# Optimization experiments

Hardware: AMD Instinct MI355X
Metric: run time of the kernel (lower is better)

## Reference

```python
import math
import jax, jax.numpy as jnp
from jax import lax

D_MODEL = 1024
BATCH = 4
SEQ = 8192
DEPTH = 2

GRID_W = 64
CTX_LEN = 256
Q_BLOCK = 128
ROPE_BASE = 10000.0
LN_EPS = 1e-6
RMS_EPS = 1e-6
DN_ALPHA = (2 * DEPTH) ** 0.25
DN_BETA = (8 * DEPTH) ** -0.25
FOURIER_GROUPS = 4
FOURIER_GROUP_DIM = D_MODEL // 8
FOURIER_WIDTH = FOURIER_GROUPS * FOURIER_GROUP_DIM
MLA_HEADS = 8
MLA_Q_LORA = D_MODEL // 4
MLA_KV_LORA = D_MODEL // 4
MLA_NOPE = 64
MLA_ROPE = 32
MLA_V = 64
MLA_SCALE = (MLA_NOPE + MLA_ROPE) ** -0.5
MLA_IN_WIDTH = FOURIER_WIDTH + MLA_Q_LORA + MLA_KV_LORA + MLA_ROPE
DIFF_HEADS = 8
DIFF_HEAD_DIM = 64
DIFF_QK_WIDTH = DIFF_HEADS * 2 * DIFF_HEAD_DIM
DIFF_V_WIDTH = DIFF_HEADS * 2 * DIFF_HEAD_DIM
DIFF_SCALE = DIFF_HEAD_DIM ** -0.5
FF_HIDDEN = int(math.ceil(8 * D_MODEL / 3 / 256)) * 256


def layer_norm(x, g=None, b=None):
    xf = x.astype(jnp.float32)
    mu = jnp.mean(xf, axis=-1, keepdims=True)
    var = jnp.mean(jnp.square(xf - mu), axis=-1, keepdims=True)
    y = (xf - mu) * lax.rsqrt(var + LN_EPS)
    if g is not None:
        y = y * g.astype(jnp.float32) + b.astype(jnp.float32)
    return y.astype(x.dtype)


def rms_norm(x, g):
    xf = x.astype(jnp.float32)
    y = xf * lax.rsqrt(jnp.mean(jnp.square(xf), axis=-1, keepdims=True) + RMS_EPS) * g.astype(jnp.float32)
    return y.astype(x.dtype)


def axial_rope(x, rows, cols):
    quarter = x.shape[-1] // 4
    inv = 1.0 / (ROPE_BASE ** (jnp.arange(quarter, dtype=jnp.float32) / quarter))
    bshape = (x.shape[1],) + (1,) * (x.ndim - 3) + (quarter,)
    xf = x.astype(jnp.float32)
    outs = []
    for pos, xh in ((rows, xf[..., :2 * quarter]), (cols, xf[..., 2 * quarter:])):
        ang = (pos.astype(jnp.float32)[:, None] * inv).reshape(bshape)
        cos, sin = jnp.cos(ang), jnp.sin(ang)
        x1, x2 = xh[..., :quarter], xh[..., quarter:]
        outs += [x1 * cos - x2 * sin, x1 * sin + x2 * cos]
    return jnp.concatenate(outs, axis=-1).astype(x.dtype)


def to_blocks(a):
    b, s = a.shape[0], a.shape[1]
    return jnp.moveaxis(a.reshape((b, s // Q_BLOCK, Q_BLOCK) + a.shape[2:]), 1, 0)


def from_blocks(o):
    nb, b, blk = o.shape[0], o.shape[1], o.shape[2]
    return jnp.moveaxis(o, 0, 1).reshape((b, nb * blk) + o.shape[3:])


def fourier_mix(u):
    b, n, _ = u.shape
    z = u.astype(jnp.float32).reshape(b, n, FOURIER_GROUPS, FOURIER_GROUP_DIM)
    z = jnp.fft.fft2(z, axes=(1, 3), norm='ortho').real
    return z.reshape(b, n, FOURIER_WIDTH).astype(u.dtype)


def mla_attend(qn, qr, kn, kr, v):
    s = jnp.einsum('bqhd,bkhd->bhqk', qn, kn) + jnp.einsum('bqhr,bkr->bhqk', qr, kr)
    p = jax.nn.softmax(s.astype(jnp.float32) * MLA_SCALE, axis=-1).astype(v.dtype)
    return jnp.einsum('bhqk,bkhd->bqhd', p, v)


def diff_attend(q, k, v, lam):
    s = jnp.einsum('bqhcd,bkhcd->bhcqk', q, k).astype(jnp.float32) * DIFF_SCALE
    p = jax.nn.softmax(s, axis=-1)
    a = (p[:, :, 0] - lam * p[:, :, 1]).astype(v.dtype)
    return jnp.einsum('bhqk,bkhe->bqhe', a, v)


def swiglu(h, w_gate, w_up, w_down):
    return (jax.nn.silu(h @ w_gate) * (h @ w_up)) @ w_down


def mixer_fourier_mla(h, hc, rows, cols, w_in, q_norm, w_uq, kv_norm, w_ukv, w_out, need_ctx):
    def project(z):
        b, n, _ = z.shape
        u = z @ w_in
        o1 = FOURIER_WIDTH
        o2 = o1 + MLA_Q_LORA
        o3 = o2 + MLA_KV_LORA
        f, cq, ckv, kr = u[..., :o1], u[..., o1:o2], u[..., o2:o3], u[..., o3:]
        q = (rms_norm(cq, q_norm) @ w_uq).reshape(b, n, MLA_HEADS, MLA_NOPE + MLA_ROPE)
        kv = (rms_norm(ckv, kv_norm) @ w_ukv).reshape(b, n, MLA_HEADS, MLA_NOPE + MLA_V)
        return f, q[..., :MLA_NOPE], q[..., MLA_NOPE:], kv[..., :MLA_NOPE], kv[..., MLA_NOPE:], kr

    b, s, _ = h.shape
    f, qn, qr, kn, v, kr = project(h)
    qr = axial_rope(qr, rows, cols)
    kr = axial_rope(kr, rows, cols)
    fc, qnc, qrc, knc, vc, krc = project(hc)
    kn_all = jnp.concatenate([knc, kn], axis=1)
    kr_all = jnp.concatenate([krc, kr], axis=1)
    v_all = jnp.concatenate([vc, v], axis=1)
    att = from_blocks(lax.map(lambda qb: mla_attend(qb[0], qb[1], kn_all, kr_all, v_all),
                              (to_blocks(qn), to_blocks(qr))))
    y = jnp.concatenate([fourier_mix(f), att.reshape(b, s, MLA_HEADS * MLA_V)], axis=-1) @ w_out
    yc = None
    if need_ctx:
        attc = mla_attend(qnc, qrc, knc, krc, vc)
        yc = jnp.concatenate([fourier_mix(fc), attc.reshape(b, hc.shape[1], MLA_HEADS * MLA_V)], axis=-1) @ w_out
    return y, yc


def mixer_diff(h, hc, rows, cols, w_in, lambda_q1, lambda_k1, lambda_q2, lambda_k2, subln, w_out,
               lambda_init, need_ctx):
    def project(z):
        b, n, _ = z.shape
        u = z @ w_in
        q = u[..., :DIFF_QK_WIDTH].reshape(b, n, DIFF_HEADS, 2, DIFF_HEAD_DIM)
        k = u[..., DIFF_QK_WIDTH:2 * DIFF_QK_WIDTH].reshape(b, n, DIFF_HEADS, 2, DIFF_HEAD_DIM)
        v = u[..., 2 * DIFF_QK_WIDTH:].reshape(b, n, DIFF_HEADS, 2 * DIFF_HEAD_DIM)
        return q, k, v

    def finish(o):
        b, n = o.shape[0], o.shape[1]
        o = rms_norm(o, subln) * (1.0 - lambda_init)
        return o.reshape(b, n, DIFF_V_WIDTH) @ w_out

    f32 = jnp.float32
    lam = (jnp.exp(jnp.sum(lambda_q1.astype(f32) * lambda_k1.astype(f32)))
           - jnp.exp(jnp.sum(lambda_q2.astype(f32) * lambda_k2.astype(f32))) + lambda_init)
    q, k, v = project(h)
    q = axial_rope(q, rows, cols)
    k = axial_rope(k, rows, cols)
    qc, kc, vc = project(hc)
    k_all = jnp.concatenate([kc, k], axis=1)
    v_all = jnp.concatenate([vc, v], axis=1)
    att = from_blocks(lax.map(lambda qb: diff_attend(qb, k_all, v_all, lam), to_blocks(q)))
    y = finish(att)
    yc = finish(diff_attend(qc, kc, vc, lam)) if need_ctx else None
    return y, yc


def setup_inputs(seed: int = 0) -> dict:
    key = jax.random.key(seed)
    ks = iter(jax.random.split(key, 48))

    def nrm(shape, scale):
        return jax.random.normal(next(ks), shape, jnp.float32) * scale

    def gain(n):
        return 1.0 + nrm((n,), 0.02)

    d = D_MODEL
    inp = {}
    inp['x'] = nrm((BATCH, SEQ, d), 1.0)
    inp['c'] = nrm((BATCH, d), 1.0)
    inp['ctx'] = nrm((BATCH, CTX_LEN, d), 1.0)
    inp['c_ctx'] = nrm((d,), 1.0)
    inp['l0_w_mod'] = nrm((d, 6 * d), 0.5 * d ** -0.5)
    inp['l0_b_mod'] = nrm((6 * d,), 0.02)
    inp['l0_w_in'] = nrm((d, MLA_IN_WIDTH), d ** -0.5)
    inp['l0_q_norm'] = gain(MLA_Q_LORA)
    inp['l0_w_uq'] = nrm((MLA_Q_LORA, MLA_HEADS * (MLA_NOPE + MLA_ROPE)), MLA_Q_LORA ** -0.5)
    inp['l0_kv_norm'] = gain(MLA_KV_LORA)
    inp['l0_w_ukv'] = nrm((MLA_KV_LORA, MLA_HEADS * (MLA_NOPE + MLA_V)), MLA_KV_LORA ** -0.5)
    inp['l0_w_out'] = nrm((FOURIER_WIDTH + MLA_HEADS * MLA_V, d), DN_BETA * (FOURIER_WIDTH + MLA_HEADS * MLA_V) ** -0.5)
    inp['l0_ln1_g'] = gain(d)
    inp['l0_ln1_b'] = nrm((d,), 0.02)
    inp['l0_w_gate'] = nrm((d, FF_HIDDEN), d ** -0.5)
    inp['l0_w_up'] = nrm((d, FF_HIDDEN), d ** -0.5)
    inp['l0_w_down'] = nrm((FF_HIDDEN, d), DN_BETA * FF_HIDDEN ** -0.5)
    inp['l0_ln2_g'] = gain(d)
    inp['l0_ln2_b'] = nrm((d,), 0.02)
    inp['l1_w_mod'] = nrm((d, 6 * d), 0.5 * d ** -0.5)
    inp['l1_b_mod'] = nrm((6 * d,), 0.02)
    inp['l1_w_in'] = nrm((d, 2 * DIFF_QK_WIDTH + DIFF_V_WIDTH), d ** -0.5)
    inp['l1_lambda_q1'] = nrm((DIFF_HEAD_DIM,), 0.1)
    inp['l1_lambda_k1'] = nrm((DIFF_HEAD_DIM,), 0.1)
    inp['l1_lambda_q2'] = nrm((DIFF_HEAD_DIM,), 0.1)
    inp['l1_lambda_k2'] = nrm((DIFF_HEAD_DIM,), 0.1)
    inp['l1_subln'] = gain(2 * DIFF_HEAD_DIM)
    inp['l1_w_out'] = nrm((DIFF_V_WIDTH, d), DN_BETA * DIFF_V_WIDTH ** -0.5)
    inp['l1_ln1_g'] = gain(d)
    inp['l1_ln1_b'] = nrm((d,), 0.02)
    inp['l1_w_gate'] = nrm((d, FF_HIDDEN), d ** -0.5)
    inp['l1_w_up'] = nrm((d, FF_HIDDEN), d ** -0.5)
    inp['l1_w_down'] = nrm((FF_HIDDEN, d), DN_BETA * FF_HIDDEN ** -0.5)
    inp['l1_ln2_g'] = gain(d)
    inp['l1_ln2_b'] = nrm((d,), 0.02)
    return inp


def reference(x, c, ctx, c_ctx,
              l0_w_mod, l0_b_mod, l0_w_in, l0_q_norm, l0_w_uq, l0_kv_norm, l0_w_ukv, l0_w_out,
              l0_ln1_g, l0_ln1_b, l0_w_gate, l0_w_up, l0_w_down, l0_ln2_g, l0_ln2_b,
              l1_w_mod, l1_b_mod, l1_w_in, l1_lambda_q1, l1_lambda_k1, l1_lambda_q2, l1_lambda_k2,
              l1_subln, l1_w_out, l1_ln1_g, l1_ln1_b, l1_w_gate, l1_w_up, l1_w_down, l1_ln2_g, l1_ln2_b):
    s = x.shape[1]
    ROWS = s // GRID_W
    rows = jnp.repeat(jnp.arange(ROWS, dtype=jnp.int32), GRID_W)
    cols = jnp.tile(jnp.arange(GRID_W, dtype=jnp.int32), ROWS)

    layers = [
        dict(w_mod=l0_w_mod, b_mod=l0_b_mod, ln1_g=l0_ln1_g, ln1_b=l0_ln1_b, w_gate=l0_w_gate,
             w_up=l0_w_up, w_down=l0_w_down, ln2_g=l0_ln2_g, ln2_b=l0_ln2_b,
             mix=(l0_w_in, l0_q_norm, l0_w_uq, l0_kv_norm, l0_w_ukv, l0_w_out)),
        dict(w_mod=l1_w_mod, b_mod=l1_b_mod, ln1_g=l1_ln1_g, ln1_b=l1_ln1_b, w_gate=l1_w_gate,
             w_up=l1_w_up, w_down=l1_w_down, ln2_g=l1_ln2_g, ln2_b=l1_ln2_b,
             mix=(l1_w_in, l1_lambda_q1, l1_lambda_k1, l1_lambda_q2, l1_lambda_k2, l1_subln, l1_w_out)),
    ]

    xc = ctx
    for i in range(DEPTH):
        p = layers[i]
        need_ctx = i < DEPTH - 1
        sh1, sc1, g1, sh2, sc2, g2 = jnp.split(jax.nn.silu(c)[:, None, :] @ p['w_mod'] + p['b_mod'], 6, axis=-1)
        csh1, csc1, cg1, csh2, csc2, cg2 = jnp.split(jax.nn.silu(c_ctx) @ p['w_mod'] + p['b_mod'], 6, axis=-1)
        h = layer_norm(x) * (1.0 + sc1) + sh1
        hc = layer_norm(xc) * (1.0 + csc1) + csh1
        if i % 2 == 0:
            y, yc = mixer_fourier_mla(h, hc, rows, cols, *p['mix'], need_ctx)
        else:
            lambda_init = 0.8 - 0.6 * math.exp(-0.3 * i)
            y, yc = mixer_diff(h, hc, rows, cols, *p['mix'], lambda_init, need_ctx)
        x = layer_norm(DN_ALPHA * x + g1 * y, p['ln1_g'], p['ln1_b'])
        h = layer_norm(x) * (1.0 + sc2) + sh2
        x = layer_norm(DN_ALPHA * x + g2 * swiglu(h, p['w_gate'], p['w_up'], p['w_down']), p['ln2_g'], p['ln2_b'])
        if need_ctx:
            xc = layer_norm(DN_ALPHA * xc + cg1 * yc, p['ln1_g'], p['ln1_b'])
# ... rest of the reference not shown
```

## Files before the change

### kernel.hip

```cpp
#include <hip/hip_runtime.h>
#include <hip/hip_cooperative_groups.h>
#include <cstdio>
#include <cstdint>
namespace cg = cooperative_groups;

#ifndef MK_MULTI
#define MK_MULTI 0
#endif

#define DI __device__ __forceinline__
#define LAS __attribute__((address_space(3)))
typedef unsigned short bf16_t;
typedef short bf16x8 __attribute__((ext_vector_type(8)));
typedef float f32x4 __attribute__((ext_vector_type(4)));
typedef float f32x2 __attribute__((ext_vector_type(2)));
typedef float f32x16 __attribute__((ext_vector_type(16)));
typedef unsigned u32x4 __attribute__((ext_vector_type(4)));
typedef unsigned u32x2 __attribute__((ext_vector_type(2)));
typedef __bf16 bf16x2_t __attribute__((ext_vector_type(2)));

constexpr int DM = 1024, NB = 4, SEQ = 8192, CTX = 256, TPB = SEQ + CTX  , ROWS = NB * TPB  , FF = 2816;
constexpr int NRT = ROWS / 256;
constexpr float LN_EPS = 1e-6f, RMS_EPS = 1e-6f;
constexpr float DN_ALPHA = 1.41421356237f;
constexpr float LOG2E = 1.4426950408889634f;
constexpr float MLA_QSCALE = 0.10206207261596577f * LOG2E;
constexpr float DIFF_QSCALE = 0.125f * LOG2E;
constexpr float LAMBDA_INIT = 0.35550906f;

constexpr size_t MiB = 1u << 20;
constexpr size_t WS_MOD = 0;
constexpr size_t WS_TAB16 = 256 * 1024;
constexpr size_t WS_TAB8 = WS_TAB16 + 16384;
constexpr size_t WS_BAR = 512 * 1024;
constexpr size_t WS_XC = 1 * MiB;
constexpr size_t WS_W = 5 * MiB;
constexpr size_t W_IN0 = WS_W;
constexpr size_t W_UQ = W_IN0 + 1280 * 1024 * 2;
constexpr size_t W_KN = W_UQ + 768 * 256 * 2;
constexpr size_t W_V0 = W_KN + 512 * 256 * 2;
constexpr size_t W_OUT0 = W_V0 + 512 * 256 * 2;
constexpr size_t W_GU0 = W_OUT0 + 1024 * 1024 * 2;
constexpr size_t W_D0 = W_GU0 + 5632 * 1024 * 2;
constexpr size_t W_QK1 = W_D0 + 1024 * 2816 * 2;
constexpr size_t W_V1 = W_QK1 + 2048 * 1024 * 2;
constexpr size_t W_OUT1 = W_V1 + 1024 * 1024 * 2;
constexpr size_t W_GU1 = W_OUT1 + 1024 * 1024 * 2;
constexpr size_t W_D1 = W_GU1 + 5632 * 1024 * 2;
constexpr size_t W_DC = W_D1 + 1024 * 2816 * 2;
constexpr size_t W_D256 = W_DC + 256 * 128 * 2;
constexpr size_t W_END = W_D256 + 256 * 512 * 2;
static_assert(W_END <= 56 * MiB, "weights region");
constexpr size_t WS_DN = 56 * MiB;
constexpr size_t WS_R2 = 184 * MiB;
constexpr size_t WS_R3 = 250 * MiB;
constexpr size_t WS_R4 = WS_R3 + (size_t)ROWS * 1280 * 2;
constexpr size_t WS_CQN = WS_R4, WS_CKVN = WS_R4 + (size_t)ROWS * 256 * 2;
constexpr size_t WS_R5 = WS_R4 + (size_t)ROWS * 512 * 2;
constexpr size_t WS_Q = WS_R5;
constexpr size_t WS_KN = WS_Q + (size_t)ROWS * 768 * 2;
constexpr size_t WS_KR = WS_KN + (size_t)ROWS * 512 * 2;
constexpr size_t WS_VT0 = WS_KR + (size_t)ROWS * 32 * 2;
constexpr size_t WS_END = WS_VT0 + (size_t)512 * ROWS * 2;
constexpr size_t WS_Y0 = WS_R5;
constexpr size_t WS_PS = WS_R3 + (size_t)ROWS * DM * 2;
static_assert(WS_PS + (size_t)4 * 4096 * 512 * 2 <= WS_R4, "ps");
constexpr size_t WS_VT1 = WS_R3 + (size_t)ROWS * 2048 * 2;
static_assert(WS_END <= 512 * MiB, "workspace");
static_assert(WS_VT1 + (size_t)1024 * ROWS * 2 <= WS_END, "vt1");
static_assert(WS_R3 + (size_t)ROWS * FF * 2 <= WS_END, "hid");

DI int otid() { int t = threadIdx.x; asm volatile("" : "+v"(t)); return t; }
DI float wave_sum(float v) {
#pragma unroll
    for (int o = 1; o < 64; o <<= 1) v += __shfl_xor(v, o);
    return v;
}
DI unsigned cvtpk(float lo, float hi) { f32x2 v = {lo, hi}; bf16x2_t b = __builtin_convertvector(v, bf16x2_t); return __builtin_bit_cast(unsigned, b); }
DI float bf2f(unsigned short b) { return __uint_as_float(((unsigned)b) << 16); }
DI float bflo(unsigned w) { return __uint_as_float(w << 16); }
DI float bfhi(unsigned w) { return __uint_as_float(w & 0xffff0000u); }

namespace pg8 {
constexpr int BM = 256, BK = 64, HALF = 128, HTB = HALF * BK * 2, STAGE_BYTES = 8 * HTB, NXCD = 8, WGM = 8;
__host__ __device__ __forceinline__ int lds_byte(int r, int c) { const int st = (r >> 4) * 2 + (c >> 5), rr = r & 15, cc = c & 31, ob = rr * 64 + cc * 2; return st * 1024 + (ob ^ (((ob >> 9) & 1) << 5)); }
__host__ __device__ __forceinline__ void stage_rc(int b, int& R, int& C) { const int st = b / 1024, sb = b % 1024, swz = sb ^ (((sb >> 9) & 1) << 5); R = (st >> 1) * 16 + swz / 64; C = (st & 1) * 32 + (swz % 64) / 2; }
// ... 373 lines not shown
DI void transpose_item(const float* W, int K, int N, int job, unsigned char* ws, LAS float* scr, int item, int lane) {
    const int nblk = N / 32, kb = item / nblk, nb = item % nblk, k0 = 64 * kb, n0 = 32 * nb;
#pragma unroll 8
    for (int i = 0; i < 32; ++i) { const int kk = 2 * i + (lane >> 5); scr[kk * 33 + (lane & 31)] = W[(size_t)(k0 + kk) * N + n0 + (lane & 31)]; }
    asm volatile("s_waitcnt lgkmcnt(0)" ::: "memory");
    const int c = lane & 7;
#pragma unroll
    for (int j = 0; j < 4; ++j) { const int n = (lane >> 3) + 8 * j; const LAS float* s = scr + (8 * c) * 33 + n;
        u32x4 o; o.x = cvtpk(s[0 * 33], s[1 * 33]); o.y = cvtpk(s[2 * 33], s[3 * 33]); o.z = cvtpk(s[4 * 33], s[5 * 33]); o.w = cvtpk(s[6 * 33], s[7 * 33]);
        bf16_t* dst = tr_dst(job, n0 + n, ws); *(u32x4*)(dst + k0 + 8 * c) = o; }
    asm volatile("s_waitcnt lgkmcnt(0)" ::: "memory");
}

DI void prologue(const Args& a, LAS unsigned char* lds) {
    unsigned char* ws = a.ws;
    const int tid = otid(), lane = tid & 63, wave = tid >> 6;
    const int G = gridDim.x, gw = blockIdx.x * 8 + wave, NGW = G * 8;
    const long gt = (long)blockIdx.x * 512 + tid, NGT = (long)G * 512;
    {
        LAS float* scr = (LAS float*)(lds + wave * 16384);
        const int jin[12] = {I0_WIN, I0_WUQ, I0_WUKV, I0_WOUT, I0_WG, I0_WU, I0_WD, I1_WIN, I1_WOUT, I1_WG, I1_WU, I1_WD};
        const int jK[12] = {1024, 256, 256, 1024, 1024, 1024, 2816, 1024, 1024, 1024, 1024, 2816};
        const int jN[12] = {1056, 768, 1024, 1024, 2816, 2816, 1024, 3072, 1024, 2816, 2816, 1024};
        int base = 0;
#pragma unroll
        for (int j = 0; j < 12; ++j) { const int items = (jK[j] / 64) * (jN[j] / 32);
            for (int it = gw; it < items; it += NGW) transpose_item(a.in[jin[j]], jK[j], jN[j], j, ws, scr, it, lane);
            base += items; }
        u32x4 z = {0u, 0u, 0u, 0u};
        for (long i = gt; i < (1280 - 1056) * 1024 / 8; i += NGT) ((u32x4*)((bf16_t*)(ws + W_IN0) + (size_t)1056 * 1024))[i] = z;
    }
    {
        const float sc = 0.011048543456039806f;
        for (long i = gt; i < (long)4096 * 2048; i += NGT) { const int k = (int)(i >> 11), c8 = (int)(i & 2047) * 8; const int part = c8 >> 13, n0 = c8 & 8191; float v[8];
#pragma unroll
            for (int e = 0; e < 8; ++e) { const float ph = (float)((k * (n0 + e)) & 8191) * (1.0f / 8192.0f); v[e] = (part ? __builtin_amdgcn_sinf(ph) : __builtin_amdgcn_cosf(ph)) * sc; }
            u32x4 o; o.x = cvtpk(v[0], v[1]); o.y = cvtpk(v[2], v[3]); o.z = cvtpk(v[4], v[5]); o.w = cvtpk(v[6], v[7]);
            *(u32x4*)((bf16_t*)(ws + WS_DN) + (size_t)k * 16384 + c8) = o; }
        for (long i = gt; i < 256 * 512; i += NGT) { const int k = (int)(i >> 9), c = (int)(i & 511), part = c >> 8, n = c & 255; const float ph = (float)((k * n) & 255) * (1.0f / 256.0f);
            const float v = (part ? __builtin_amdgcn_sinf(ph) : __builtin_amdgcn_cosf(ph)) * 0.0625f; ((bf16_t*)(ws + W_D256))[i] = (bf16_t)(cvtpk(v, 0.f) & 0xffffu); }
        for (long i = gt; i < 256 * 128; i += NGT) { const int rr = (int)(i >> 7), c = (int)(i & 127), part = rr >> 7, l = rr & 127; const float ph = (float)((l * c) & 127) * (1.0f / 128.0f);
            const float v = (part ? -__builtin_amdgcn_sinf(ph) : __builtin_amdgcn_cosf(ph)) * 0.08838834764831845f; ((bf16_t*)(ws + W_DC))[i] = (bf16_t)(cvtpk(v, 0.f) & 0xffffu); }
        for (long i = gt; i < 128 * 16; i += NGT) { const int pos = (int)(i >> 4), f = (int)(i & 15); const float inv = 1.0f / powf(10000.0f, (float)f / 16.0f); const float ang = (float)pos * inv;
            ((f32x2*)(ws + WS_TAB16))[i] = (f32x2){cosf(ang), sinf(ang)}; }
        for (long i = gt; i < 128 * 8; i += NGT) { const int pos = (int)(i >> 3), f = (int)(i & 7); const float inv = 1.0f / powf(10000.0f, (float)f / 8.0f); const float ang = (float)pos * inv;
            ((f32x2*)(ws + WS_TAB8))[i] = (f32x2){cosf(ang), sinf(ang)}; }
    }
    {
        LAS float* red = (LAS float*)lds;
        for (int it = blockIdx.x; it < 2 * 96; it += G) {
            __syncthreads();
            const int layer = it / 96, n = (it % 96) * 64 + lane; const float* w = a.in[layer ? I1_WMOD : I0_WMOD]; const float* bm = a.in[layer ? I1_BMOD : I0_BMOD];
            float acc[5] = {0.f, 0.f, 0.f, 0.f, 0.f};
            for (int kk = 0; kk < 128; ++kk) { const int k = wave * 128 + kk; const float wv = w[(size_t)k * 6144 + n];
#pragma unroll
                for (int cls = 0; cls < 5; ++cls) { const float cv = cls < 4 ? a.in[I_C][cls * 1024 + k] : a.in[I_CCTX][k]; const float sl = cv / (1.0f + __expf(-cv)); acc[cls] += sl * wv; } }
#pragma unroll
            for (int cls = 0; cls < 5; ++cls) red[(wave * 5 + cls) * 64 + lane] = acc[cls];
            __syncthreads();
            if (tid < 320) { const int cls = tid >> 6, l = tid & 63; float s = 0.f;
#pragma unroll
                for (int w8 = 0; w8 < 8; ++w8) s += red[(w8 * 5 + cls) * 64 + l];
                const int nn = (it % 96) * 64 + l; ((float*)(ws + WS_MOD))[(size_t)(layer * 5 + cls) * 6144 + nn] = s + bm[nn]; }
        }
        __syncthreads();
    }
}

struct RowPass {
    const float* xl; const float* xc;
    float* ol; float* oc;
// ... 31 lines not shown
#pragma unroll
        for (int jj = 0; jj < 4; ++jj) { const int c0 = 4 * lane + 256 * jj; const f32x4 g = *(const f32x4*)(P.lng + c0), bb = *(const f32x4*)(P.lnb + c0); v[jj] = (v[jj] - mean) * rstd * g + bb; }
        if (xd) {
#pragma unroll
            for (int jj = 0; jj < 4; ++jj) *(f32x4*)(xd + xoff + 4 * lane + 256 * jj) = v[jj];
        }
    }
    if (P.H) {
        float mean, rstd; ln_stats(v, mean, rstd);
        const float* sc = P.mod2 + (size_t)cls * 6144 + P.sc_off; const float* sh = P.mod2 + (size_t)cls * 6144 + P.sh_off;
#pragma unroll
        for (int jj = 0; jj < 4; ++jj) { const int c0 = 4 * lane + 256 * jj; const f32x4 s1 = *(const f32x4*)(sc + c0), s0 = *(const f32x4*)(sh + c0);
            const f32x4 hh = (v[jj] - mean) * rstd * (s1 + 1.0f) + s0; u32x2 w; w.x = cvtpk(hh[0], hh[1]); w.y = cvtpk(hh[2], hh[3]);
            *(u32x2*)(P.H + (size_t)m * DM + c0) = w; }
    }
}
DI void p3_row(const Args& a, int m, int lane) {
    unsigned char* ws = a.ws; const bf16_t* U = (const bf16_t*)(ws + WS_R3) + (size_t)m * 1280;
    const u32x2 qw = *(const u32x2*)(U + 512 + 4 * lane), kw = *(const u32x2*)(U + 768 + 4 * lane);
    float q[4] = {bflo(qw.x), bfhi(qw.x), bflo(qw.y), bfhi(qw.y)}, k[4] = {bflo(kw.x), bfhi(kw.x), bflo(kw.y), bfhi(kw.y)};
    const float qs = wave_sum(q[0] * q[0] + q[1] * q[1] + q[2] * q[2] + q[3] * q[3]), ks = wave_sum(k[0] * k[0] + k[1] * k[1] + k[2] * k[2] + k[3] * k[3]);
    const float qr = 1.0f / sqrtf(qs * (1.0f / 256.0f) + RMS_EPS), kr_ = 1.0f / sqrtf(ks * (1.0f / 256.0f) + RMS_EPS);
    const f32x4 qg = *(const f32x4*)(a.in[I0_QN] + 4 * lane), kg = *(const f32x4*)(a.in[I0_KVN] + 4 * lane);
    u32x2 w; w.x = cvtpk(q[0] * qr * qg[0], q[1] * qr * qg[1]); w.y = cvtpk(q[2] * qr * qg[2], q[3] * qr * qg[3]);
    *(u32x2*)((bf16_t*)(ws + WS_CQN) + (size_t)m * 256 + 4 * lane) = w;
    w.x = cvtpk(k[0] * kr_ * kg[0], k[1] * kr_ * kg[1]); w.y = cvtpk(k[2] * kr_ * kg[2], k[3] * kr_ * kg[3]);
    *(u32x2*)((bf16_t*)(ws + WS_CKVN) + (size_t)m * 256 + 4 * lane) = w;
    const int d = lane & 31, t = d >> 3, f = d & 7; const float val = bf2f(U[1024 + d]); const float par = __shfl_xor(val, 8);
    const int j = m % TPB, tt = j - CTX; float outv = val;
    if (tt >= 0) { const int pos = (t < 2) ? (tt >> 6) : (tt & 63); const f32x2 cs = ((const f32x2*)(ws + WS_TAB8))[pos * 8 + f];
        outv = (t & 1) ? (par * cs[1] + val * cs[0]) : (val * cs[0] - par * cs[1]); }
    if (lane < 32) ((bf16_t*)(ws + WS_KR))[(size_t)m * 32 + 16 * (t & 1) + 8 * (t >> 1) + f] = (bf16_t)(cvtpk(outv, 0.f) & 0xffffu);
}
DI void mirror_items(const Args& a, int gw, int NGW, int lane) {
    unsigned char* ws = a.ws; bf16_t* MIX = (bf16_t*)(ws + WS_R3); const bf16_t* At = (const bf16_t*)(ws + WS_R2);
    for (int it = gw; it < NB * 512; it += NGW) { const int b = it >> 9, ch = it & 511; const bf16_t* src = At + (size_t)ch * ROWS + b * TPB + CTX; float s = 0.f;
        for (int i = 0; i < 16; ++i) { const u32x4 w = *(const u32x4*)(src + (i * 64 + lane) * 8);
            s += (bflo(w.x) - bfhi(w.x)) + (bflo(w.y) - bfhi(w.y)) + (bflo(w.z) - bfhi(w.z)) + (bflo(w.w) - bfhi(w.w)); }
        s = wave_sum(s) * 0.011048543456039806f;
        if (lane == 0) MIX[(size_t)(b * TPB + CTX + 4096) * DM + ch] = (bf16_t)(cvtpk(s, 0.f) & 0xffffu); }
    const bf16_t* PS = (const bf16_t*)(ws + WS_PS);
    for (int it = gw; it < NB * 4096; it += NGW) { const int b = it >> 12, k = it & 4095;
        bf16_t* src = MIX + (size_t)(b * TPB + CTX + k) * DM + 8 * lane; const u32x4 pc = *(const u32x4*)src; const u32x4 ps = *(const u32x4*)(PS + ((size_t)(b * 4096 + k)) * 512 + 8 * lane);
        u32x4 sm, df;
        sm.x = cvtpk(bflo(pc.x) + bflo(ps.x), bfhi(pc.x) + bfhi(ps.x)); df.x = cvtpk(bflo(pc.x) - bflo(ps.x), bfhi(pc.x) - bfhi(ps.x));
        sm.y = cvtpk(bflo(pc.y) + bflo(ps.y), bfhi(pc.y) + bfhi(ps.y)); df.y = cvtpk(bflo(pc.y) - bflo(ps.y), bfhi(pc.y) - bfhi(ps.y));
        sm.z = cvtpk(bflo(pc.z) + bflo(ps.z), bfhi(pc.z) + bfhi(ps.z)); df.z = cvtpk(bflo(pc.z) - bflo(ps.z), bfhi(pc.z) - bfhi(ps.z));
        sm.w = cvtpk(bflo(pc.w) + bflo(ps.w), bfhi(pc.w) + bfhi(ps.w)); df.w = cvtpk(bflo(pc.w) - bflo(ps.w), bfhi(pc.w) - bfhi(ps.w));
        *(u32x4*)src = sm;
        if (k >= 1) *(u32x4*)(MIX + (size_t)(b * TPB + CTX + 8192 - k) * DM + 8 * lane) = df; }
}

DI bool attn_unit_map(int L, int nunits_big, int& bh, int& qb) {
    if (L < nunits_big) { const int i = L >> 8, c = L & 255; bh = 4 * (c & 7) + i; qb = 1 + (c >> 3); return true; }
    bh = L - nunits_big; qb = 0; return bh < 32;
}
DI void attn_mla_unit(const Args& a, LAS unsigned char* lds, int bh, int qb) {
    unsigned char* ws = a.ws; const int tid = otid(), lane = tid & 63, wave = tid >> 6, r = lane & 31, h = lane >> 5;
    const int b = bh >> 3, hd = bh & 7; const int m = b * TPB + qb * 256 + wave * 32 + r;
    const bf16_t* Q = (const bf16_t*)(ws + WS_Q) + (size_t)m * 768;
    const bf16_t* KN = (const bf16_t*)(ws + WS_KN) + (size_t)(b * TPB) * 512 + hd * 64;
    const bf16_t* KR = (const bf16_t*)(ws + WS_KR) + (size_t)(b * TPB) * 32;
    const bf16_t* VT = (const bf16_t*)(ws + WS_VT0) + (size_t)(hd * 64) * ROWS + b * TPB;
    f32x16 o[2]; float l;
    attn_core<64, 32, 64>(o, l, lds, Q + hd * 64, Q + 512 + hd * 32, KN, 512, KR, 32, VT, ROWS, qb == 0 ? CTX / 64 : TPB / 64);
    const float il = 1.0f / l; bf16_t* dst = (bf16_t*)(ws + WS_R3) + (size_t)m * DM + 512 + hd * 64;
#pragma unroll
    for (int blk = 0; blk < 2; ++blk)
#pragma unroll
        for (int g = 0; g < 4; ++g) { u32x2 w; w.x = cvtpk(o[blk][4 * g] * il, o[blk][4 * g + 1] * il); w.y = cvtpk(o[blk][4 * g + 2] * il, o[blk][4 * g + 3] * il);
// ... 7 lines not shown
    bf16_t* dst = (bf16_t*)(ws + WS_R2) + (size_t)m * DM + hd * 128;
    f32x16 o[4]; float l;
    {
        const bf16_t* q = QK + (size_t)m * 2048 + (hd * 2) * 64; const bf16_t* k = QK + (size_t)(b * TPB) * 2048 + 1024 + (hd * 2) * 64;
        attn_core<64, 0, 128>(o, l, lds, q, q, k, 2048, k, 2048, VT, ROWS, TPB / 64);
        const float il = 1.0f / l;
#pragma unroll
        for (int blk = 0; blk < 4; ++blk)
#pragma unroll
            for (int g = 0; g < 4; ++g) { u32x2 w; w.x = cvtpk(o[blk][4 * g] * il, o[blk][4 * g + 1] * il); w.y = cvtpk(o[blk][4 * g + 2] * il, o[blk][4 * g + 3] * il); *(u32x2*)(dst + 32 * blk + 8 * g + 4 * h) = w; }
    }
    {
        const bf16_t* q = QK + (size_t)m * 2048 + (hd * 2 + 1) * 64; const bf16_t* k = QK + (size_t)(b * TPB) * 2048 + 1024 + (hd * 2 + 1) * 64;
        attn_core<64, 0, 128>(o, l, lds, q, q, k, 2048, k, 2048, VT, ROWS, TPB / 64);
    }
    const float il = lam / l; float ss = 0.f;
#pragma unroll
    for (int blk = 0; blk < 4; ++blk)
#pragma unroll
        for (int g = 0; g < 4; ++g) { const u32x2 aw = *(const u32x2*)(dst + 32 * blk + 8 * g + 4 * h);
            const float x0 = bflo(aw.x) - o[blk][4 * g] * il, x1 = bfhi(aw.x) - o[blk][4 * g + 1] * il, x2 = bflo(aw.y) - o[blk][4 * g + 2] * il, x3 = bfhi(aw.y) - o[blk][4 * g + 3] * il;
            o[blk][4 * g] = x0; o[blk][4 * g + 1] = x1; o[blk][4 * g + 2] = x2; o[blk][4 * g + 3] = x3; ss += (x0 * x0 + x1 * x1) + (x2 * x2 + x3 * x3); }
    ss += __shfl_xor(ss, 32);
    const float rn = (1.0f - LAMBDA_INIT) / sqrtf(ss * (1.0f / 128.0f) + RMS_EPS);
    const float* sub = a.in[I1_SUBLN];
#pragma unroll
    for (int blk = 0; blk < 4; ++blk)
#pragma unroll
        for (int g = 0; g < 4; ++g) { const int d0 = 32 * blk + 8 * g + 4 * h; const f32x4 sg = *(const f32x4*)(sub + d0);
            u32x2 w; w.x = cvtpk(o[blk][4 * g] * rn * sg[0], o[blk][4 * g + 1] * rn * sg[1]); w.y = cvtpk(o[blk][4 * g + 2] * rn * sg[2], o[blk][4 * g + 3] * rn * sg[3]);
            *(u32x2*)(dst + d0) = w; }
}

constexpr int NPHASES = 18;
constexpr int LDS_BYTES = 147456;
struct GOp { int kind; pg8::Gemm g; bf16_t* O; int ldc, o_bs, ai_extra; float scale; int q_tiles, rope_from; };

DI bool get_gemm(int ph, int sub, const Args& a, GOp& op) {
    unsigned char* ws = a.ws;
    bf16_t* R2 = (bf16_t*)(ws + WS_R2); bf16_t* R3 = (bf16_t*)(ws + WS_R3);
    op.kind = 0; op.o_bs = 0; op.ai_extra = 0; op.scale = 1.0f; op.q_tiles = 0; op.rope_from = 0;
    pg8::Gemm& g = op.g; g.nB = 1; g.a_bs = 0; g.b_bs = 0; g.rot = 0; g.a_seg = 0; g.b_seg = 0; g.skipctx = 0;
#define SETK(k_) do { g.K = (k_); g.kseg = (k_) / 64; g.a_seg = (k_); g.b_seg = (k_); } while (0)
    switch (ph * 8 + sub) {
    case 2 * 8 + 0:
        g.A = R2; g.a_rs = 1024; g.nM = NRT; g.Bt = (const bf16_t*)(ws + W_IN0); g.b_rs = 1024; g.nN = 5; SETK(1024); op.O = R3; op.ldc = 1280; return true;
    case 3 * 8 + 0:
        g.A = (const bf16_t*)(ws + W_DC); g.a_rs = 128; g.nM = 1; g.Bt = R3; g.b_rs = 1280; g.nN = NRT; g.nB = 4; g.b_bs = 128; SETK(128);
        op.O = R2; op.ldc = ROWS; op.o_bs = 128 * ROWS; op.ai_extra = 384 * ROWS; return true;
    case 4 * 8 + 0:
        op.kind = 1; g.A = (const bf16_t*)(ws + WS_CQN); g.a_rs = 256; g.nM = NRT; g.Bt = (const bf16_t*)(ws + W_UQ); g.b_rs = 256; g.nN = 3; SETK(256);
        op.O = (bf16_t*)(ws + WS_Q); op.ldc = 768; op.scale = MLA_QSCALE; op.q_tiles = 3; op.rope_from = 2; return true;
    case 4 * 8 + 1:
        g.A = (const bf16_t*)(ws + WS_CKVN); g.a_rs = 256; g.nM = NRT; g.Bt = (const bf16_t*)(ws + W_KN); g.b_rs = 256; g.nN = 2; SETK(256); g.rot = 140;
        op.O = (bf16_t*)(ws + WS_KN); op.ldc = 512; return true;
    case 4 * 8 + 2:
        g.A = (const bf16_t*)(ws + W_V0); g.a_rs = 256; g.nM = 2; g.Bt = (const bf16_t*)(ws + WS_CKVN); g.b_rs = 256; g.nN = NRT; SETK(256); g.rot = 148;
        op.O = (bf16_t*)(ws + WS_VT0); op.ldc = ROWS; return true;
    case 4 * 8 + 3:
        g.A = (const bf16_t*)(ws + WS_DN); g.a_rs = 16384; g.nM = 16; g.Bt = R2 + CTX; g.b_rs = ROWS; g.nN = 2; g.nB = 4; g.b_bs = TPB; SETK(8192); g.rot = 152;
        op.O = R3 + (size_t)CTX * DM; op.ldc = DM; op.o_bs = TPB * DM; return true;
    case 4 * 8 + 4:
        g.A = (const bf16_t*)(ws + WS_DN) + 8192; g.a_rs = 16384; g.nM = 16; g.Bt = R2 + CTX + (size_t)512 * ROWS; g.b_rs = ROWS; g.nN = 2; g.nB = 4; g.b_bs = TPB; SETK(8192); g.rot = 24;
        op.O = (bf16_t*)(ws + WS_PS); op.ldc = 512; op.o_bs = 4096 * 512; return true;
    case 4 * 8 + 5:
        g.A = (const bf16_t*)(ws + W_D256); g.a_rs = 512; g.nM = 1; g.Bt = R2; g.b_rs = ROWS; g.nN = 2; g.nB = 4; g.b_bs = TPB; g.K = 512; g.kseg = 4; g.a_seg = 256; g.b_seg = 512 * ROWS; g.rot = 0;
        op.O = R3; op.ldc = DM; op.o_bs = TPB * DM; return true;
    case 6 * 8 + 0:
        g.A = R3; g.a_rs = 1024; g.nM = NRT; g.Bt = (const bf16_t*)(ws + W_OUT0); g.b_rs = 1024; g.nN = 4; SETK(1024); op.O = (bf16_t*)(ws + WS_Y0); op.ldc = DM; return true;
    case 8 * 8 + 0: case 15 * 8 + 0:
        op.kind = 3; g.A = R2; g.a_rs = 1024; g.nM = (ph == 8 ? NRT : 128); g.skipctx = (ph != 8); g.Bt = (const bf16_t*)(ws + (ph == 8 ? W_GU0 : W_GU1)); g.b_rs = 1024; g.nN = 22; SETK(1024); op.O = R3; op.ldc = FF; return true;
    case 9 * 8 + 0: case 16 * 8 + 0:
        g.A = R3; g.a_rs = FF; g.nM = (ph == 9 ? NRT : 128); g.skipctx = (ph != 9); g.Bt = (const bf16_t*)(ws + (ph == 9 ? W_D0 : W_D1)); g.b_rs = FF; g.nN = 4; SETK(FF); op.O = R2; op.ldc = DM; return true;
    case 11 * 8 + 0:
        op.kind = 2; g.A = R2; g.a_rs = 1024; g.nM = NRT; g.Bt = (const bf16_t*)(ws + W_QK1); g.b_rs = 1024; g.nN = 8; SETK(1024);
        op.O = R3; op.ldc = 2048; op.scale = DIFF_QSCALE; op.q_tiles = 4; op.rope_from = 0; return true;
    case 11 * 8 + 1:
        g.A = (const bf16_t*)(ws + W_V1); g.a_rs = 1024; g.nM = 4; g.Bt = R2; g.b_rs = 1024; g.nN = NRT; SETK(1024); g.rot = 32;
        op.O = (bf16_t*)(ws + WS_VT1); op.ldc = ROWS; return true;
    case 13 * 8 + 0:
        g.A = R2; g.a_rs = 1024; g.nM = 128; g.skipctx = 1; g.Bt = (const bf16_t*)(ws + W_OUT1); g.b_rs = 1024; g.nN = 4; SETK(1024); op.O = R3; op.ldc = DM; return true;
    default: return false;
    }
#undef SETK
}

DI bool get_rowpass(int ph, const Args& a, RowPass& P) {
    unsigned char* ws = a.ws; const float* MOD0 = (const float*)(ws + WS_MOD); const float* MOD1 = MOD0 + 5 * 6144;
    float* XC = (float*)(ws + WS_XC); bf16_t* R2 = (bf16_t*)(ws + WS_R2);
    switch (ph) {
    case 1:  P = RowPass{a.in[I_X], a.in[I_CTX], nullptr, nullptr, nullptr, MOD0, 0, nullptr, nullptr, MOD0, 1024, 0, R2, 0}; return true;
    case 7:  P = RowPass{a.in[I_X], a.in[I_CTX], a.out, XC, (const bf16_t*)(ws + WS_Y0), MOD0, 2048, a.in[I0_LN1G], a.in[I0_LN1B], MOD0, 4096, 3072, R2, 0}; return true;
    case 10: P = RowPass{a.out, XC, a.out, XC, R2, MOD0, 5120, a.in[I0_LN2G], a.in[I0_LN2B], MOD1, 1024, 0, R2, 0}; return true;
    case 14: P = RowPass{a.out, XC, a.out, XC, (const bf16_t*)(ws + WS_R3), MOD1, 2048, a.in[I1_LN1G], a.in[I1_LN1B], MOD1, 4096, 3072, R2, 1}; return true;
    case 17: P = RowPass{a.out, XC, a.out, XC, R2, MOD1, 5120, a.in[I1_LN2G], a.in[I1_LN2B], MOD1, 0, 0, nullptr, 1}; return true;
    default: return false;
    }
}

__global__ void __launch_bounds__(512, 2) fwd_kernel(Args a) {
    extern __shared__ __attribute__((aligned(16))) unsigned char lds_raw[];
    LAS unsigned char* lds = (LAS unsigned char*)lds_raw;
    const int G = gridDim.x;
    volatile LAS unsigned* bst = (volatile LAS unsigned*)(lds + LDS_BYTES - 64);
    if (threadIdx.x < 2) bst[threadIdx.x] = 0u;
    __syncthreads();
    XcdBarrier xbar = xcd_barrier_post((unsigned*)(a.ws + WS_BAR), bst);
    for (int ph = a.ph_lo; ph < a.ph_hi; ++ph) {
        const int tid = otid(), lane = tid & 63, wave = __builtin_amdgcn_readfirstlane(tid >> 6);
        const int gw = blockIdx.x * 8 + wave, NGW = G * 8;
#ifndef NO_PRO
        if (ph == 0) prologue(a, lds);
#endif
        RowPass P;
        if (get_rowpass(ph, a, P)) { for (int m = gw; m < ROWS; m += NGW) row_pass(P, m, lane); }
        if (ph == 3) { for (int m = gw; m < ROWS; m += NGW) p3_row(a, m, lane); }
#ifndef NO_MLA
        if (ph == 5) {
            mirror_items(a, gw, NGW, lane);
            for (int L = blockIdx.x; ; L += G) { int bh, qb; if (!attn_unit_map(L, 1024, bh, qb)) break; attn_mla_unit(a, lds, bh, qb); }
        }
#endif
#ifndef NO_DIFF
        if (ph == 12) {
            const float p1 = wave_sum(a.in[I1_LQ1][lane] * a.in[I1_LK1][lane]), p2 = wave_sum(a.in[I1_LQ2][lane] * a.in[I1_LK2][lane]);
            const float lam = expf(p1) - expf(p2) + LAMBDA_INIT;
            for (int L = blockIdx.x; L < 1024; L += G) { int bh, qb; attn_unit_map(L, 1024, bh, qb); attn_diff_unit(a, lds, bh, qb, lam); }
        }
#endif
#ifndef NO_GEMM
        for (int sub = 0; sub < 8; ++sub) {
            GOp op; if (!get_gemm(ph, sub, a, op)) break;
            pg8::StaticOrder S; S.init(op.g.nM, op.g.nN, op.g.nB, G, (int)blockIdx.x, op.g.rot, op.g.skipctx);
            if (op.kind == 0) { pg8::EpiStore E{op.O, op.ldc, op.o_bs, op.ai_extra, op.scale}; pg8::gemm_phase(lds, op.g, S, E); }
            else if (op.kind == 1) { pg8::EpiRope<8> E{op.O, op.ldc, op.scale, op.q_tiles, op.rope_from, (const f32x2*)(a.ws + WS_TAB8)}; pg8::gemm_phase(lds, op.g, S, E); }
            else if (op.kind == 2) { pg8::EpiRope<16> E{op.O, op.ldc, op.scale, op.q_tiles, op.rope_from, (const f32x2*)(a.ws + WS_TAB16)}; pg8::gemm_phase(lds, op.g, S, E); }
            else { pg8::EpiSwiglu E{op.O, op.ldc}; pg8::gemm_phase(lds, op.g, S, E); }
        }
#endif
        if (ph + 1 < a.ph_hi) { if (ph == a.ph_lo) { __threadfence(); cg::this_grid().sync(); } else xcd_barrier(xbar); }
    }
}

extern "C" void kernel_launch(void* const* d_in, const int* in_sizes, int n_in, void* d_out, int out_size, void* d_ws, size_t ws_size, hipStream_t stream) {
    static int grid = 0;
    if (grid == 0) {
        if (n_in != 35 || ws_size < WS_END) { fprintf(stderr, "kernel_launch: unexpected n_in %d / ws %zu (need %zu)\n", n_in, ws_size, (size_t)WS_END); grid = -1; return; }
        int dev = 0, cus = 0, per_cu = 0;
        hipGetDevice(&dev); hipDeviceGetAttribute(&cus, hipDeviceAttributeMultiprocessorCount, dev);
        hipFuncSetAttribute((const void*)fwd_kernel, hipFuncAttributeMaxDynamicSharedMemorySize, LDS_BYTES);
        hipOccupancyMaxActiveBlocksPerMultiprocessor(&per_cu, (const void*)fwd_kernel, 512, LDS_BYTES);
        if (per_cu < 1) { fprintf(stderr, "kernel_launch: occupancy query says %d blocks/CU\n", per_cu); per_cu = 1; }
        (void)hipGetLastError();
        grid = cus * 1;
    }
    if (grid < 0) return;
    Args a{};
    for (int i = 0; i < 35; ++i) a.in[i] = (const float*)d_in[i];
    a.out = (float*)d_out; a.ws = (unsigned char*)d_ws;
#if MK_MULTI
    for (int ph = 0; ph < NPHASES; ++ph) { a.ph_lo = ph; a.ph_hi = ph + 1; hipLaunchKernelGGL(fwd_kernel, dim3(grid), dim3(512), LDS_BYTES, stream, a); }
#else
    a.ph_lo = 0; a.ph_hi = NPHASES;
    hipMemsetAsync((char*)d_ws + WS_BAR, 0, 16384, stream);
    void* args[] = {&a};
    hipError_t e = hipLaunchCooperativeKernel((const void*)fwd_kernel, dim3(grid), dim3(512), args, LDS_BYTES, stream);
    if (e != hipSuccess) fprintf(stderr, "cooperative launch failed: %s (grid %d)\n", hipGetErrorString(e), grid);
#endif
}
```

Measured before the change: 5.224 ms.

## Apply radix-4 decimation to the 8192-point DFT GEMM over positions

Adds a fold phase that does a radix-4 butterfly on the Fourier-channel activations, writing four decimated sub-sequences. The full 8192-length DFT GEMMs are replaced by eight smaller GEMMs over 2048-length DFT matrix slices. This cuts DFT multiply-adds roughly fourfold and shrinks the DFT matrix footprint. In exchange it adds an extra phase with its own grid barrier, extra workspace traffic for the folded tensor, and mirror_items now reads the folded buffer.

```diff
diff --git a/kernel.hip b/kernel.hip
--- a/kernel.hip
+++ b/kernel.hip
@@ -52,6 +52,7 @@
 constexpr size_t W_END = W_D256 + 256 * 512 * 2;
 static_assert(W_END <= 56 * MiB, "weights region");
 constexpr size_t WS_DN = 56 * MiB;
+constexpr size_t WS_AT4 = 88 * MiB;
 constexpr size_t WS_R2 = 184 * MiB;
 constexpr size_t WS_R3 = 250 * MiB;
 constexpr size_t WS_R4 = WS_R3 + (size_t)ROWS * 1280 * 2;
@@ -491,11 +492,11 @@
     }
     {
         const float sc = 0.011048543456039806f;
-        for (long i = gt; i < (long)4096 * 2048; i += NGT) { const int k = (int)(i >> 11), c8 = (int)(i & 2047) * 8; const int part = c8 >> 13, n0 = c8 & 8191; float v[8];
-#pragma unroll
-            for (int e = 0; e < 8; ++e) { const float ph = (float)((k * (n0 + e)) & 8191) * (1.0f / 8192.0f); v[e] = (part ? __builtin_amdgcn_sinf(ph) : __builtin_amdgcn_cosf(ph)) * sc; }
+        for (long i = gt; i < (long)4 * 2 * 1024 * 256; i += NGT) { const long idx = i * 8; const int n0 = (int)(idx & 2047), kq = (int)(idx >> 11) & 1023, part = (int)(idx >> 21) & 1, rr = (int)(idx >> 22); const int k = 4 * kq + rr; float v[8];
+#pragma unroll
+            for (int e = 0; e < 8; ++e) { const float ph = (float)((k * (n0 + e)) & 8191) * (1.0f / 8192.0f); v[e] = (part ? __builtin_amdgcn_sinf(ph) : __builtin_amdgcn_cosf(ph)) * ((part && rr == 3) ? -sc : sc); }
             u32x4 o; o.x = cvtpk(v[0], v[1]); o.y = cvtpk(v[2], v[3]); o.z = cvtpk(v[4], v[5]); o.w = cvtpk(v[6], v[7]);
-            *(u32x4*)((bf16_t*)(ws + WS_DN) + (size_t)k * 16384 + c8) = o; }
+            *(u32x4*)((bf16_t*)(ws + WS_DN) + idx) = o; }
         for (long i = gt; i < 256 * 512; i += NGT) { const int k = (int)(i >> 9), c = (int)(i & 511), part = c >> 8, n = c & 255; const float ph = (float)((k * n) & 255) * (1.0f / 256.0f);
             const float v = (part ? __builtin_amdgcn_sinf(ph) : __builtin_amdgcn_cosf(ph)) * 0.0625f; ((bf16_t*)(ws + W_D256))[i] = (bf16_t)(cvtpk(v, 0.f) & 0xffffu); }
         for (long i = gt; i < 256 * 128; i += NGT) { const int rr = (int)(i >> 7), c = (int)(i & 127), part = rr >> 7, l = rr & 127; const float ph = (float)((l * c) & 127) * (1.0f / 128.0f);
@@ -593,10 +594,42 @@
         outv = (t & 1) ? (par * cs[1] + val * cs[0]) : (val * cs[0] - par * cs[1]); }
     if (lane < 32) ((bf16_t*)(ws + WS_KR))[(size_t)m * 32 + 16 * (t & 1) + 8 * (t >> 1) + f] = (bf16_t)(cvtpk(outv, 0.f) & 0xffffu);
 }
+
+DI void fold_items(const Args& a, int gw, int NGW, int lane) {
+    unsigned char* ws = a.ws; const bf16_t* At = (const bf16_t*)(ws + WS_R2); bf16_t* At4 = (bf16_t*)(ws + WS_AT4);
+    for (int it = gw; it < 512 * NB; it += NGW) { const int gl = it >> 2, b = it & 3;
+        const bf16_t* sx = At + (size_t)gl * ROWS + b * TPB + CTX; const bf16_t* sy = sx + (size_t)512 * ROWS;
+        for (int i = 0; i < 4; ++i) { const int n = (i * 64 + lane) * 8; u32x4 xw[4], yw[4];
+#pragma unroll
+            for (int j = 0; j < 4; ++j) { xw[j] = *(const u32x4*)(sx + n + 2048 * j); yw[j] = *(const u32x4*)(sy + n + 2048 * j); }
+            u32x4 o[4][2];
+#pragma unroll
+            for (int q = 0; q < 4; ++q) {
+                float cr[4][2], ci[4][2];
+#pragma unroll
+                for (int e = 0; e < 2; ++e) { float x[4], y[4];
+#pragma unroll
+                    for (int j = 0; j < 4; ++j) { x[j] = e ? bfhi(xw[j][q]) : bflo(xw[j][q]); y[j] = e ? bfhi(yw[j][q]) : bflo(yw[j][q]); }
+                    const float sx02 = x[0] + x[2], dx02 = x[0] - x[2], sx13 = x[1] + x[3], dx13 = x[1] - x[3];
+                    const float sy02 = y[0] + y[2], dy02 = y[0] - y[2], sy13 = y[1] + y[3], dy13 = y[1] - y[3];
+                    cr[0][e] = sx02 + sx13; ci[0][e] = sy02 + sy13;
+                    cr[1][e] = dx02; ci[1][e] = -dx13;
+                    cr[2][e] = sx02 - sx13; ci[2][e] = sy02 - sy13;
+                    cr[3][e] = dy13; ci[3][e] = dy02; }
+#pragma unroll
+                for (int r = 0; r < 4; ++r) { o[r][0][q] = cvtpk(cr[r][0], cr[r][1]); o[r][1][q] = cvtpk(ci[r][0], ci[r][1]); }
+            }
+#pragma unroll
+            for (int r = 0; r < 4; ++r)
+#pragma unroll
+                for (int p = 0; p < 2; ++p) *(u32x4*)(At4 + ((size_t)((r * 2 + p) * 512 + gl)) * 8192 + b * 2048 + n) = o[r][p];
+        }
+    }
+}
 DI void mirror_items(const Args& a, int gw, int NGW, int lane) {
     unsigned char* ws = a.ws; bf16_t* MIX = (bf16_t*)(ws + WS_R3); const bf16_t* At = (const bf16_t*)(ws + WS_R2);
-    for (int it = gw; it < NB * 512; it += NGW) { const int b = it >> 9, ch = it & 511; const bf16_t* src = At + (size_t)ch * ROWS + b * TPB + CTX; float s = 0.f;
-        for (int i = 0; i < 16; ++i) { const u32x4 w = *(const u32x4*)(src + (i * 64 + lane) * 8);
+    for (int it = gw; it < NB * 512; it += NGW) { const int b = it >> 9, ch = it & 511; const bf16_t* src = (const bf16_t*)(ws + WS_AT4) + (size_t)ch * 8192 + b * 2048; float s = 0.f;
+        for (int i = 0; i < 4; ++i) { const u32x4 w = *(const u32x4*)(src + (i * 64 + lane) * 8);
             s += (bflo(w.x) - bfhi(w.x)) + (bflo(w.y) - bfhi(w.y)) + (bflo(w.z) - bfhi(w.z)) + (bflo(w.w) - bfhi(w.w)); }
         s = wave_sum(s) * 0.011048543456039806f;
         if (lane == 0) MIX[(size_t)(b * TPB + CTX + 4096) * DM + ch] = (bf16_t)(cvtpk(s, 0.f) & 0xffffu); }
@@ -670,7 +703,7 @@
             *(u32x2*)(dst + d0) = w; }
 }
 
-constexpr int NPHASES = 18;
+constexpr int NPHASES = 19;
 constexpr int LDS_BYTES = 147456;
 struct GOp { int kind; pg8::Gemm g; bf16_t* O; int ldc, o_bs, ai_extra; float scale; int q_tiles, rope_from; };
 
@@ -680,43 +713,50 @@
     op.kind = 0; op.o_bs = 0; op.ai_extra = 0; op.scale = 1.0f; op.q_tiles = 0; op.rope_from = 0;
     pg8::Gemm& g = op.g; g.nB = 1; g.a_bs = 0; g.b_bs = 0; g.rot = 0; g.a_seg = 0; g.b_seg = 0; g.skipctx = 0;
 #define SETK(k_) do { g.K = (k_); g.kseg = (k_) / 64; g.a_seg = (k_); g.b_seg = (k_); } while (0)
-    switch (ph * 8 + sub) {
-    case 2 * 8 + 0:
+    switch (ph * 16 + sub) {
+    case 2 * 16 + 0:
         g.A = R2; g.a_rs = 1024; g.nM = NRT; g.Bt = (const bf16_t*)(ws + W_IN0); g.b_rs = 1024; g.nN = 5; SETK(1024); op.O = R3; op.ldc = 1280; return true;
-    case 3 * 8 + 0:
+    case 3 * 16 + 0:
         g.A = (const bf16_t*)(ws + W_DC); g.a_rs = 128; g.nM = 1; g.Bt = R3; g.b_rs = 1280; g.nN = NRT; g.nB = 4; g.b_bs = 128; SETK(128);
         op.O = R2; op.ldc = ROWS; op.o_bs = 128 * ROWS; op.ai_extra = 384 * ROWS; return true;
-    case 4 * 8 + 0:
+    case 4 * 16 + 0:
         op.kind = 1; g.A = (const bf16_t*)(ws + WS_CQN); g.a_rs = 256; g.nM = NRT; g.Bt = (const bf16_t*)(ws + W_UQ); g.b_rs = 256; g.nN = 3; SETK(256);
         op.O = (bf16_t*)(ws + WS_Q); op.ldc = 768; op.scale = MLA_QSCALE; op.q_tiles = 3; op.rope_from = 2; return true;
-    case 4 * 8 + 1:
+    case 4 * 16 + 1:
         g.A = (const bf16_t*)(ws + WS_CKVN); g.a_rs = 256; g.nM = NRT; g.Bt = (const bf16_t*)(ws + W_KN); g.b_rs = 256; g.nN = 2; SETK(256); g.rot = 140;
         op.O = (bf16_t*)(ws + WS_KN); op.ldc = 512; return true;
-    case 4 * 8 + 2:
+    case 4 * 16 + 2:
         g.A = (const bf16_t*)(ws + W_V0); g.a_rs = 256; g.nM = 2; g.Bt = (const bf16_t*)(ws + WS_CKVN); g.b_rs = 256; g.nN = NRT; SETK(256); g.rot = 148;
         op.O = (bf16_t*)(ws + WS_VT0); op.ldc = ROWS; return true;
-    case 4 * 8 + 3:
-        g.A = (const bf16_t*)(ws + WS_DN); g.a_rs = 16384; g.nM = 16; g.Bt = R2 + CTX; g.b_rs = ROWS; g.nN = 2; g.nB = 4; g.b_bs = TPB; SETK(8192); g.rot = 152;
-        op.O = R3 + (size_t)CTX * DM; op.ldc = DM; op.o_bs = TPB * DM; return true;
-    case 4 * 8 + 4:
-        g.A = (const bf16_t*)(ws + WS_DN) + 8192; g.a_rs = 16384; g.nM = 16; g.Bt = R2 + CTX + (size_t)512 * ROWS; g.b_rs = ROWS; g.nN = 2; g.nB = 4; g.b_bs = TPB; SETK(8192); g.rot = 24;
-        op.O = (bf16_t*)(ws + WS_PS); op.ldc = 512; op.o_bs = 4096 * 512; return true;
-    case 4 * 8 + 5:
+    case 4 * 16 + 3: case 4 * 16 + 4: case 4 * 16 + 5: case 4 * 16 + 6: case 4 * 16 + 7: case 4 * 16 + 8: case 4 * 16 + 9: case 4 * 16 + 10: {
+        const int rp = sub - 3, rr = rp >> 1, part = rp & 1;
+        g.a_rs = 2048; g.nM = 4; g.b_rs = 8192; g.nN = 2; g.nB = 4; g.b_bs = 2048;
+        if ((rr & 1) == 0) {
+            g.A = (const bf16_t*)(ws + WS_DN) + (size_t)rp * 1024 * 2048; g.Bt = (const bf16_t*)(ws + WS_AT4) + (size_t)rp * 512 * 8192; SETK(2048);
+        } else {
+            g.A = (const bf16_t*)(ws + WS_DN) + (size_t)(rr * 2) * 1024 * 2048; g.Bt = (const bf16_t*)(ws + WS_AT4) + (size_t)((part ? 3 : 1) * 2) * 512 * 8192;
+            g.K = 4096; g.kseg = 32; g.a_seg = 1024 * 2048; g.b_seg = 512 * 8192; if (rr == 3 && part == 1) op.scale = -1.0f;
+        }
+        g.rot = (152 + 32 * rp) & 255;
+        if (part == 0) { op.O = R3 + (size_t)(CTX + rr) * DM; op.ldc = 4 * DM; op.o_bs = TPB * DM; }
+        else { op.O = (bf16_t*)(ws + WS_PS) + rr * 512; op.ldc = 4 * 512; op.o_bs = 4096 * 512; }
+        return true; }
+    case 4 * 16 + 11:
         g.A = (const bf16_t*)(ws + W_D256); g.a_rs = 512; g.nM = 1; g.Bt = R2; g.b_rs = ROWS; g.nN = 2; g.nB = 4; g.b_bs = TPB; g.K = 512; g.kseg = 4; g.a_seg = 256; g.b_seg = 512 * ROWS; g.rot = 0;
         op.O = R3; op.ldc = DM; op.o_bs = TPB * DM; return true;
-    case 6 * 8 + 0:
+    case 6 * 16 + 0:
         g.A = R3; g.a_rs = 1024; g.nM = NRT; g.Bt = (const bf16_t*)(ws + W_OUT0); g.b_rs = 1024; g.nN = 4; SETK(1024); op.O = (bf16_t*)(ws + WS_Y0); op.ldc = DM; return true;
-    case 8 * 8 + 0: case 15 * 8 + 0:
+    case 8 * 16 + 0: case 15 * 16 + 0:
         op.kind = 3; g.A = R2; g.a_rs = 1024; g.nM = (ph == 8 ? NRT : 128); g.skipctx = (ph != 8); g.Bt = (const bf16_t*)(ws + (ph == 8 ? W_GU0 : W_GU1)); g.b_rs = 1024; g.nN = 22; SETK(1024); op.O = R3; op.ldc = FF; return true;
-    case 9 * 8 + 0: case 16 * 8 + 0:
+    case 9 * 16 + 0: case 16 * 16 + 0:
         g.A = R3; g.a_rs = FF; g.nM = (ph == 9 ? NRT : 128); g.skipctx = (ph != 9); g.Bt = (const bf16_t*)(ws + (ph == 9 ? W_D0 : W_D1)); g.b_rs = FF; g.nN = 4; SETK(FF); op.O = R2; op.ldc = DM; return true;
-    case 11 * 8 + 0:
+    case 11 * 16 + 0:
         op.kind = 2; g.A = R2; g.a_rs = 1024; g.nM = NRT; g.Bt = (const bf16_t*)(ws + W_QK1); g.b_rs = 1024; g.nN = 8; SETK(1024);
         op.O = R3; op.ldc = 2048; op.scale = DIFF_QSCALE; op.q_tiles = 4; op.rope_from = 0; return true;
-    case 11 * 8 + 1:
+    case 11 * 16 + 1:
         g.A = (const bf16_t*)(ws + W_V1); g.a_rs = 1024; g.nM = 4; g.Bt = R2; g.b_rs = 1024; g.nN = NRT; SETK(1024); g.rot = 32;
         op.O = (bf16_t*)(ws + WS_VT1); op.ldc = ROWS; return true;
-    case 13 * 8 + 0:
+    case 13 * 16 + 0:
         g.A = R2; g.a_rs = 1024; g.nM = 128; g.skipctx = 1; g.Bt = (const bf16_t*)(ws + W_OUT1); g.b_rs = 1024; g.nN = 4; SETK(1024); op.O = R3; op.ldc = DM; return true;
     default: return false;
     }
@@ -744,7 +784,8 @@
     if (threadIdx.x < 2) bst[threadIdx.x] = 0u;
     __syncthreads();
     XcdBarrier xbar = xcd_barrier_post((unsigned*)(a.ws + WS_BAR), bst);
-    for (int ph = a.ph_lo; ph < a.ph_hi; ++ph) {
+    for (int pos = a.ph_lo; pos < a.ph_hi; ++pos) {
+        const int ph = pos <= 3 ? pos : (pos == 4 ? 18 : pos - 1);
         const int tid = otid(), lane = tid & 63, wave = __builtin_amdgcn_readfirstlane(tid >> 6);
         const int gw = blockIdx.x * 8 + wave, NGW = G * 8;
 #ifndef NO_PRO
@@ -753,6 +794,7 @@
         RowPass P;
         if (get_rowpass(ph, a, P)) { for (int m = gw; m < ROWS; m += NGW) row_pass(P, m, lane); }
         if (ph == 3) { for (int m = gw; m < ROWS; m += NGW) p3_row(a, m, lane); }
+        if (ph == 18) fold_items(a, gw, NGW, lane);
 #ifndef NO_MLA
         if (ph == 5) {
             mirror_items(a, gw, NGW, lane);
@@ -767,7 +809,7 @@
         }
 #endif
 #ifndef NO_GEMM
-        for (int sub = 0; sub < 8; ++sub) {
+        for (int sub = 0; sub < 16; ++sub) {
             GOp op; if (!get_gemm(ph, sub, a, op)) break;
             pg8::StaticOrder S; S.init(op.g.nM, op.g.nN, op.g.nB, G, (int)blockIdx.x, op.g.rot, op.g.skipctx);
             if (op.kind == 0) { pg8::EpiStore E{op.O, op.ldc, op.o_bs, op.ai_extra, op.scale}; pg8::gemm_phase(lds, op.g, S, E); }
@@ -776,7 +818,7 @@
             else { pg8::EpiSwiglu E{op.O, op.ldc}; pg8::gemm_phase(lds, op.g, S, E); }
         }
 #endif
-        if (ph + 1 < a.ph_hi) { if (ph == a.ph_lo) { __threadfence(); cg::this_grid().sync(); } else xcd_barrier(xbar); }
+        if (pos + 1 < a.ph_hi) { if (pos == a.ph_lo) { __threadfence(); cg::this_grid().sync(); } else xcd_barrier(xbar); }
     }
 }
 
```

New measurement: 5.108 ms. 1.02x faster.
